# Optimization experiments

Measured on AMD Instinct MI355X. Metric: run time of the kernel, lower is better.

The kernel has to match this reference:

```python
"""Hybrid decoder trunk: DEPTH pre-RMSNorm residual layers, each = (parallel gated token-mixer block) + (conv-gated MLP), followed by a final RMSNorm.

Token-mixer block (Griffin-style parallel merge): h = RMSNorm(x); one combined input projection h @ w_in whose columns are partitioned into
  [gated-DeltaNet q|k|v (short-conv'd), decay logits, beta logits, output gate | Conformer GLU input | memory cross-attn queries | 3 branch gates].
  branch A: gated DeltaNet (causal short conv on q/k/v, L2-normed q/k, per-head decay, chunked delta rule, per-head gated RMSNorm) -> D_MODEL
  branch B: Conformer conv module (GLU -> causal depthwise conv w=31 -> LayerNorm -> swish -> pointwise) -> D_MODEL
  branch C: 4-head cross-attention into mem (B, 256, D_MODEL) -> D_MODEL
  merged = sum_i sigmoid(gate_i) * y_i (per channel), x += merged @ w_o.
Channel mixer: x += W_down(silu(causal_dwconv3(W_g h)) * W_v h), h = RMSNorm(x).

Inputs: x (BATCH, SEQ, D_MODEL), mem (BATCH, 256, D_MODEL), per-layer parameters stacked on a leading DEPTH axis.
Output: (BATCH, SEQ, D_MODEL).
"""
import math
import jax, jax.numpy as jnp
from jax import lax

D_MODEL = 1024
BATCH = 4
SEQ = 4096
DEPTH = 2

MEM_LEN = 256
EPS = 1e-6
GDN_HEADS = 4
GDN_DK = 128
GDN_DV = 128
GDN_CONV = 4
GDN_CHUNK = 64
QK_A = GDN_HEADS * GDN_DK
V_A = GDN_HEADS * GDN_DV
QKV_A = 2 * QK_A + V_A
CONV_CH = 512
CONV_K = 31
XA_HEADS = 4
XA_DH = 128
XA_W = XA_HEADS * XA_DH
N_BRANCH = 3
FFN_DIM = 2816
FFN_CONV = 3
IN_DIM = QKV_A + GDN_HEADS + GDN_HEADS + V_A + 2 * CONV_CH + XA_W + N_BRANCH * D_MODEL


def _split_points():
    p0 = QKV_A
    p1 = p0 + GDN_HEADS
    p2 = p1 + GDN_HEADS
    p3 = p2 + V_A
    p4 = p3 + 2 * CONV_CH
    p5 = p4 + XA_W
    return [p0, p1, p2, p3, p4, p5]


def rmsnorm(x, w):
    xf = x.astype(jnp.float32)
    y = xf * lax.rsqrt(jnp.mean(xf * xf, axis=-1, keepdims=True) + EPS)
    return (y * w.astype(jnp.float32)).astype(x.dtype)


def layernorm(x, w, b):
    xf = x.astype(jnp.float32)
    mu = jnp.mean(xf, axis=-1, keepdims=True)
    var = jnp.mean(jnp.square(xf - mu), axis=-1, keepdims=True)
    y = (xf - mu) * lax.rsqrt(var + EPS)
    return (y * w.astype(jnp.float32) + b.astype(jnp.float32)).astype(x.dtype)


def causal_dwconv(x, w):
    K, C = w.shape
    return lax.conv_general_dilated(
        x, w[:, None, :].astype(x.dtype), window_strides=(1,), padding=[(K - 1, 0)],
        dimension_numbers=('NWC', 'WIO', 'NWC'), feature_group_count=C)


def l2norm(x):
    xf = x.astype(jnp.float32)
    return xf * lax.rsqrt(jnp.sum(xf * xf, axis=-1, keepdims=True) + EPS)


def gated_delta_rule(q, k, v, g, beta):
    """Chunked gated delta rule. q,k: (B,S,H,dk) L2-normed; v: (B,S,H,dv);
    g: (B,S,H) per-step log decay (<= 0); beta: (B,S,H) in (0,1). Returns (B,S,H,dv) float32.
    S_t = exp(g_t) S_{t-1} (I - beta_t k_t k_t^T) + beta_t k_t v_t^T ; o_t = S_t^T q_t / sqrt(dk)."""
    Bn, Sn, H, dk = q.shape
    dv = v.shape[-1]
    C = GDN_CHUNK
    N = Sn // C
    f32 = jnp.float32

    def chunk(t):
        t = t.astype(f32).reshape((Bn, N, C, H) + t.shape[3:])
        return jnp.swapaxes(t, 2, 3)

    q = chunk(q) * (dk ** -0.5)
    k = chunk(k)
    v = chunk(v)
    beta = chunk(beta)
    g = jnp.cumsum(chunk(g), axis=-1)
    idx = jnp.arange(C)
    causal = idx[:, None] >= idx[None, :]
    strict = idx[:, None] > idx[None, :]
    decay = jnp.exp(jnp.where(causal, g[..., :, None] - g[..., None, :], -jnp.inf))
    kb = k * beta[..., None]
    A = jnp.where(strict, jnp.einsum('bnhid,bnhjd->bnhij', kb, k) * decay, 0.0)
    eye = jnp.eye(C, dtype=f32)
    T = lax.linalg.triangular_solve(eye + A, jnp.broadcast_to(eye, A.shape), left_side=True, lower=True)
    u = jnp.einsum('bnhij,bnhje->bnhie', T, v * beta[..., None])
    w = jnp.einsum('bnhij,bnhjd->bnhid', T, kb * jnp.exp(g)[..., None])
    qk = jnp.where(causal, jnp.einsum('bnhid,bnhjd->bnhij', q, k) * decay, 0.0)
    q_dec = q * jnp.exp(g)[..., None]
    g_last = g[..., -1]
    k_dec = k * jnp.exp(g_last[..., None] - g)[..., None]

    def step(state, inp):
        qd_c, kd_c, u_c, w_c, qk_c, gl_c = inp
        v_new = u_c - jnp.einsum('bhcd,bhde->bhce', w_c, state)
        o = jnp.einsum('bhcd,bhde->bhce', qd_c, state) + jnp.einsum('bhij,bhje->bhie', qk_c, v_new)
        state = state * jnp.exp(gl_c)[..., None, None] + jnp.einsum('bhcd,bhce->bhde', kd_c, v_new)
        return state, o

    xs = tuple(jnp.moveaxis(t, 1, 0) for t in (q_dec, k_dec, u, w, qk, g_last))
    s0 = jnp.zeros((Bn, H, dk, dv), f32)
    _, o = lax.scan(step, s0, xs)
    return jnp.transpose(o, (1, 0, 3, 2, 4)).reshape(Bn, Sn, H, dv)


def setup_inputs(seed: int = 0) -> dict:
    key = jax.random.key(seed)
    ks = jax.random.split(key, 32)
    f32 = jnp.float32
    L = DEPTH

    def nrm(k, shape, fan_in):
        return jax.random.normal(k, shape, f32) * (fan_in ** -0.5)

    def gain(k, shape):
        return 1.0 + 0.02 * jax.random.normal(k, shape, f32)

    def bias(k, shape):
        return 0.02 * jax.random.normal(k, shape, f32)

    dt = jnp.exp(jax.random.uniform(ks[5], (L, GDN_HEADS), f32, math.log(1e-3), math.log(1e-1)))
    return {
        'x': jax.random.normal(ks[0], (BATCH, SEQ, D_MODEL), f32),
        'mem': jax.random.normal(ks[1], (BATCH, MEM_LEN, D_MODEL), f32),
        'norm_mix': gain(ks[2], (L, D_MODEL)),
        'w_in': nrm(ks[3], (L, D_MODEL, IN_DIM), D_MODEL),
        'gdn_conv_w': nrm(ks[4], (L, GDN_CONV, QKV_A), GDN_CONV),
        'gdn_dt_bias': dt + jnp.log(-jnp.expm1(-dt)),
        'gdn_a_log': jnp.log(jax.random.uniform(ks[6], (L, GDN_HEADS), f32, 1.0, 16.0)),
        'gdn_norm': gain(ks[7], (L, GDN_DV)),
        'w_gdn_out': nrm(ks[8], (L, V_A, D_MODEL), V_A),
        'cc_glu_b': bias(ks[9], (L, 2 * CONV_CH)),
        'cc_dw_w': nrm(ks[10], (L, CONV_K, CONV_CH), CONV_K),
        'cc_dw_b': bias(ks[11], (L, CONV_CH)),
        'cc_ln_w': gain(ks[12], (L, CONV_CH)),
        'cc_ln_b': bias(ks[13], (L, CONV_CH)),
        'w_cc_out': nrm(ks[14], (L, CONV_CH, D_MODEL), CONV_CH),
        'mem_norm': gain(ks[15], (L, D_MODEL)),
        'w_mem_kv': nrm(ks[16], (L, D_MODEL, 2 * XA_W), D_MODEL),
        'w_xa_out': nrm(ks[17], (L, XA_W, D_MODEL), XA_W),
        'gate_b': bias(ks[18], (L, N_BRANCH * D_MODEL)),
        'w_o': nrm(ks[19], (L, D_MODEL, D_MODEL), D_MODEL),
        'norm_ffn': gain(ks[20], (L, D_MODEL)),
        'w_up': nrm(ks[21], (L, D_MODEL, 2 * FFN_DIM), D_MODEL),
        'ffn_dw_w': nrm(ks[22], (L, FFN_CONV, FFN_DIM), FFN_CONV),
        'ffn_dw_b': bias(ks[23], (L, FFN_DIM)),
        'w_down': nrm(ks[24], (L, FFN_DIM, D_MODEL), FFN_DIM),
        'norm_final': gain(ks[25], (D_MODEL,)),
    }


def reference(x, mem, norm_mix, w_in, gdn_conv_w, gdn_dt_bias, gdn_a_log, gdn_norm, w_gdn_out,
              cc_glu_b, cc_dw_w, cc_dw_b, cc_ln_w, cc_ln_b, w_cc_out,
              mem_norm, w_mem_kv, w_xa_out, gate_b, w_o,
              norm_ffn, w_up, ffn_dw_w, ffn_dw_b, w_down, norm_final):
    Bn, Sn, D = x.shape
    Mn = mem.shape[1]
    dt = x.dtype
    f32 = jnp.float32
    for l in range(DEPTH):
        h = rmsnorm(x, norm_mix[l])
        proj = h @ w_in[l]
        qkv_a, a_a, b_a, z_a, glu_in, q_c, gate_logits = jnp.split(proj, _split_points(), axis=-1)

        qkv_a = jax.nn.silu(causal_dwconv(qkv_a, gdn_conv_w[l]))
        q_a, k_a, v_a = jnp.split(qkv_a, [QK_A, 2 * QK_A], axis=-1)
        q_a = l2norm(q_a.reshape(Bn, Sn, GDN_HEADS, GDN_DK))
        k_a = l2norm(k_a.reshape(Bn, Sn, GDN_HEADS, GDN_DK))
        v_a = v_a.reshape(Bn, Sn, GDN_HEADS, GDN_DV)
        g_a = -jnp.exp(gdn_a_log[l].astype(f32)) * jax.nn.softplus(a_a.astype(f32) + gdn_dt_bias[l].astype(f32))
        beta_a = jax.nn.sigmoid(b_a.astype(f32))
        o_a = gated_delta_rule(q_a, k_a, v_a, g_a, beta_a).astype(dt)
        o_a = rmsnorm(o_a, gdn_norm[l]) * jax.nn.silu(z_a.reshape(Bn, Sn, GDN_HEADS, GDN_DV))
        y_a = o_a.reshape(Bn, Sn, V_A) @ w_gdn_out[l]

        glu = glu_in + cc_glu_b[l]
        u = glu[..., :CONV_CH] * jax.nn.sigmoid(glu[..., CONV_CH:])
        u = causal_dwconv(u, cc_dw_w[l]) + cc_dw_b[l]
        u = jax.nn.silu(layernorm(u, cc_ln_w[l], cc_ln_b[l]))
        y_b = u @ w_cc_out[l]

        kv_m = rmsnorm(mem, mem_norm[l]) @ w_mem_kv[l]
        k_m = kv_m[..., :XA_W].reshape(Bn, Mn, XA_HEADS, XA_DH)
        v_m = kv_m[..., XA_W:].reshape(Bn, Mn, XA_HEADS, XA_DH)
        q_m = q_c.reshape(Bn, Sn, XA_HEADS, XA_DH)
        s = jnp.einsum('bshd,bmhd->bhsm', q_m, k_m).astype(f32) * (XA_DH ** -0.5)
        p = jax.nn.softmax(s, axis=-1).astype(dt)
        o_c = jnp.einsum('bhsm,bmhd->bshd', p, v_m).reshape(Bn, Sn, XA_W)
        y_c = o_c @ w_xa_out[l]

        gates = jax.nn.sigmoid((gate_logits + gate_b[l]).astype(f32)).astype(dt).reshape(Bn, Sn, N_BRANCH, D)
        merged = gates[..., 0, :] * y_a + gates[..., 1, :] * y_b + gates[..., 2, :] * y_c
        x = x + merged @ w_o[l]

        h = rmsnorm(x, norm_ffn[l])
        up = h @ w_up[l]
        g_f = causal_dwconv(up[..., :FFN_DIM], ffn_dw_w[l]) + ffn_dw_b[l]
        x = x + (jax.nn.silu(g_f) * up[..., FFN_DIM:]) @ w_down[l]
    return rmsnorm(x, norm_final)
```

## Files before the change

### kernel.hip

```cpp
#include <hip/hip_runtime.h>
#include <cstdio>
#include <cstdint>

typedef unsigned short bf16;
#define DI __device__ __forceinline__

constexpr int D = 1024, BATCH = 4, SEQ = 4096, M = BATCH * SEQ, DEPTH = 2, MEM = 256;
constexpr int IN_DIM = 6664, FF = 2816;
constexpr float EPS = 1e-6f;

DI float bf2f(bf16 v) { return __uint_as_float(((unsigned)v) << 16); }
DI bf16 f2bf(float f) { unsigned u = __float_as_uint(f); u += 0x7fffu + ((u >> 16) & 1u); return (bf16)(u >> 16); }
DI float sigm(float x) { return 1.f / (1.f + expf(-x)); }
DI float silu(float x) { return x * sigm(x); }
DI float wave_sum(float v) {
#pragma unroll
    for (int o = 1; o < 64; o <<= 1) v += __shfl_xor(v, o);
    return v;
}

__global__ void __launch_bounds__(256) k_rowprep(const float* __restrict__ x, bf16* __restrict__ xb, float* __restrict__ rowss, int rows) {
    const int row = blockIdx.x * 4 + (threadIdx.x >> 6), lane = threadIdx.x & 63;
    if (row >= rows) return;
    const float4* xr = (const float4*)(x + (size_t)row * D);
// ... 660 lines not shown
            for (int am = 0; am < 4; ++am) { const int ai = am >> 1, mh = (am & 1) * 2;
                u32x4 g[2][2], pz[2][2];
                bf16* mp0 = merged + (size_t)(row0 + ai * 128 + mh * 16) * D + u.pn * 256 + wc * 32 + 8 * fq;
#pragma unroll
                for (int m = 0; m < 2; ++m)
#pragma unroll
                    for (int bj = 0; bj < 2; ++bj) { g[m][bj] = *(const u32x4*)(gl + ((ai * 2 + bj) * 4 + mh + m) * (NTHR * 16)); pz[m][bj] = (u32x4){0u, 0u, 0u, 0u};
                        if (br > 0) pz[m][bj] = *(const u32x4*)(mp0 + (size_t)m * 16 * D + bj * 128); }
                asm volatile("" ::: "memory");
#pragma unroll
                for (int m = 0; m < 2; ++m)
#pragma unroll
                    for (int bj = 0; bj < 2; ++bj) { const u32x4 gg = g[m][bj], p = pz[m][bj]; const f32x4 a0 = acc[ai][bj][mh + m][0], a1 = acc[ai][bj][mh + m][1];
                        float o[8];
                        o[0] = __uint_as_float(gg.x << 16) * a0[0] + __uint_as_float(p.x << 16); o[1] = __uint_as_float(gg.x & 0xffff0000u) * a0[1] + __uint_as_float(p.x & 0xffff0000u);
                        o[2] = __uint_as_float(gg.y << 16) * a0[2] + __uint_as_float(p.y << 16); o[3] = __uint_as_float(gg.y & 0xffff0000u) * a0[3] + __uint_as_float(p.y & 0xffff0000u);
                        o[4] = __uint_as_float(gg.z << 16) * a1[0] + __uint_as_float(p.z << 16); o[5] = __uint_as_float(gg.z & 0xffff0000u) * a1[1] + __uint_as_float(p.z & 0xffff0000u);
                        o[6] = __uint_as_float(gg.w << 16) * a1[2] + __uint_as_float(p.w << 16); o[7] = __uint_as_float(gg.w & 0xffff0000u) * a1[3] + __uint_as_float(p.w & 0xffff0000u);
                        u32x4 w; w.x = cvt_pk_bf16(o[0], o[1]); w.y = cvt_pk_bf16(o[2], o[3]); w.z = cvt_pk_bf16(o[4], o[5]); w.w = cvt_pk_bf16(o[6], o[7]);
                        *(u32x4*)(mp0 + (size_t)m * 16 * D + bj * 128) = w; }
                asm volatile("" ::: "memory");
            }
        }
    }
};
struct SchedRes {
    const char* A; const char* W; int K, G, c;
    DI bool next(int i, GUnit& u) const {
        const int T = i * G + c; if (T >= 256) return false;
        pg8::tile_order(T, 64, 4, u.pm, u.pn); u.hrowsA = 128; u.shrink = 0; u.aux = 0; u.type = 0; u.lda = K; u.ldb = K; u.nt = K / 64;
        u.A = A + (size_t)u.pm * 256 * K * 2; u.B = W + (size_t)u.pn * 256 * K * 2; return true;
    }
};
struct EpiRes {
    const float* xin; float* xout; bf16* xb; float* rowss;
    DI void operator()(const f32x4 (&acc)[2][2][4][2], const GUnit& u, int wr, int wc, int fr, int fq, int lane, int wid) const {
        const int row0 = u.pm * 256 + wr * 64 + fr;
#pragma unroll
        for (int am = 0; am < 4; ++am) { const int ai = am >> 1, mh = (am & 1) * 2;
            f32x4 xi[2][2][2];
#pragma unroll
            for (int m = 0; m < 2; ++m)
#pragma unroll
                for (int bj = 0; bj < 2; ++bj) { const size_t off = (size_t)(row0 + ai * 128 + (mh + m) * 16) * D + u.pn * 256 + bj * 128 + wc * 32 + 8 * fq;
                    xi[m][bj][0] = *(const f32x4*)(xin + off); xi[m][bj][1] = *(const f32x4*)(xin + off + 4); }
            asm volatile("" ::: "memory");
#pragma unroll
            for (int m = 0; m < 2; ++m) { const int row = row0 + ai * 128 + (mh + m) * 16; float ss = 0.f;
#pragma unroll
                for (int bj = 0; bj < 2; ++bj) { const size_t off = (size_t)row * D + u.pn * 256 + bj * 128 + wc * 32 + 8 * fq;
                    const f32x4 x0 = xi[m][bj][0] + acc[ai][bj][mh + m][0], x1 = xi[m][bj][1] + acc[ai][bj][mh + m][1];
                    *(f32x4*)(xout + off) = x0; *(f32x4*)(xout + off + 4) = x1;
                    u32x4 w; w.x = cvt_pk_bf16(x0[0], x0[1]); w.y = cvt_pk_bf16(x0[2], x0[3]); w.z = cvt_pk_bf16(x1[0], x1[1]); w.w = cvt_pk_bf16(x1[2], x1[3]);
                    *(u32x4*)(xb + off) = w;
                    ss += (x0[0] * x0[0] + x0[1] * x0[1]) + (x0[2] * x0[2] + x0[3] * x0[3]) + (x1[0] * x1[0] + x1[1] * x1[1]) + (x1[2] * x1[2] + x1[3] * x1[3]); }
                ss += shx<16>(ss, lane); ss += shx<32>(ss, lane);
                if (fq == 0) atomicAdd(rowss + row, ss); }
            asm volatile("" ::: "memory"); }
    }
};
struct SchedFFN {
    const char* xb; const char* wup; int G, c;
    DI bool next(int i, GUnit& u) const {
        const int T = i * G + c; if (T >= 67 * 22) return false;
        pg8::tile_order(T, 67, 22, u.pm, u.pn); u.hrowsA = 124; u.shrink = 1; u.aux = 0; u.type = 0; u.lda = D; u.ldb = D; u.nt = 16;
        u.A = xb + ((long)u.pm * 248 - 2) * D * 2; u.B = wup + (size_t)u.pn * 256 * D * 2; return true;
    }
};
struct EpiFFN {
    const float* rowss; const float* cw; const float* cb; bf16* act;
    DI void operator()(const f32x4 (&acc)[2][2][4][2], const GUnit& u, int wr, int wc, int fr, int fq, int lane, int wid) const {
        const int c0 = 128 * u.pn + wc * 32 + 8 * fq;
        float w0[8], w1[8], w2[8], bb[8];
#pragma unroll
        for (int h = 0; h < 2; ++h) { const f32x4 a = *(const f32x4*)(cw + c0 + 4 * h), b = *(const f32x4*)(cw + FF + c0 + 4 * h), c = *(const f32x4*)(cw + 2 * FF + c0 + 4 * h), d = *(const f32x4*)(cb + c0 + 4 * h);
#pragma unroll
            for (int j = 0; j < 4; ++j) { w0[4 * h + j] = a[j]; w1[4 * h + j] = b[j]; w2[4 * h + j] = c[j]; bb[4 * h + j] = d[j]; } }
        float rr8[2][4];
#pragma unroll
        for (int ai = 0; ai < 2; ++ai)
#pragma unroll
            for (int m = 0; m < 4; ++m) { const int row = 248 * u.pm + 124 * ai + 62 * wr - 2 + 16 * m + fr; const int rc = row < 0 ? 0 : (row >= M ? M - 1 : row); rr8[ai][m] = rowss[rc]; }
#pragma unroll
        for (int ai = 0; ai < 2; ++ai)
#pragma unroll
// ... 9 lines not shown
                float g[8], p1[8], p2[8];
#pragma unroll
                for (int n = 0; n < 2; ++n)
#pragma unroll
                    for (int j = 0; j < 4; ++j) g[4 * n + j] = acc[ai][0][m][n][j] * r;
#pragma unroll
                for (int q = 0; q < 8; ++q) {
                    const float pq = m > 0 ? pg[q] : 0.f;
                    p1[q] = row_ror<1>(fr == 15 ? pq : g[q]); p2[q] = row_ror<2>(fr >= 14 ? pq : g[q]);
                }
                const int s = row & (SEQ - 1);
                const bool ok = (16 * m + fr >= 2) && row < M;
                float o[8];
#pragma unroll
                for (int q = 0; q < 8; ++q) {
                    float y = bb[q] + w2[q] * g[q];
                    y += (s >= 1) ? w1[q] * p1[q] : 0.f; y += (s >= 2) ? w0[q] * p2[q] : 0.f;
                    const float v = acc[ai][1][m][q >> 2][q & 3] * r;
                    o[q] = y * fsigm(y) * v;
                }
                if (ok) { u32x4 w; w.x = cvt_pk_bf16(o[0], o[1]); w.y = cvt_pk_bf16(o[2], o[3]); w.z = cvt_pk_bf16(o[4], o[5]); w.w = cvt_pk_bf16(o[6], o[7]);
                    *(u32x4*)(act + (size_t)row * FF + c0) = w; }
#pragma unroll
                for (int q = 0; q < 8; ++q) pg[q] = g[q];
            }
        }
    }
};
DI void phase_final(const MkArgs& a) {
    const int tid = hw_tid(), lane = tid & 63, wave = __builtin_amdgcn_readfirstlane(tid >> 6), bx = opq_s(blockIdx.x);
    const int gw = bx * NWAVES + wave, NGW = gridDim.x * NWAVES;
    const float* rowss = (const float*)(a.ws + WS_ROWSSA); const float* w = a.in[25];
    for (int row = gw; row < M; row += NGW) {
        float4* xr = (float4*)(a.out + (size_t)row * D); const float r = rsqrtf(rowss[row] * (1.f / D) + EPS);
#pragma unroll
        for (int j = 0; j < 4; ++j) { float4 v = xr[lane + 64 * j]; const float4 ww = ((const float4*)w)[lane + 64 * j];
            v.x *= r * ww.x; v.y *= r * ww.y; v.z *= r * ww.z; v.w *= r * ww.w; xr[lane + 64 * j] = v; }
    }
}
DI void zero_f32(float* p, int n) { for (int i = opq_s(blockIdx.x) * NTHR + hw_tid(); i < n; i += gridDim.x * NTHR) p[i] = 0.f; }

constexpr int GDNI_UNIT = 73728 + 256, GO_EGL = 73728, GO_W = 0, GO_Q = 16384, GO_K = 32768, GO_QK = 49152, GO_U = 57344;
constexpr size_t WS_EGL = 1 * MiB + 128 * 1024;
DI LAS bf16* opq_l16(LAS bf16* p) { asm volatile("" : "+v"(p)); return p; }
DI LAS float* opq_l(LAS float* p) { asm volatile("" : "+v"(p)); return p; }
DI int img128(int row, int k) { const int p = permk(k); return row * 256 + (((p >> 3) ^ (row & 15)) << 4) + ((p & 7) << 1); }
DI int img64(int row, int k) { const int p = permk(k); return row * 128 + (((p >> 3) ^ ((row >> 1) & 7)) << 4) + ((p & 7) << 1); }
DI int uidx(int c, int e) { const int ii = c & 31, hh = (ii >> 2) & 1, reg = (ii & 3) + 4 * (ii >> 3); return (((e >> 5) * 2 + (c >> 5)) * 64 + (e & 31) + 32 * hh) * 16 + reg; }

typedef float f32x16 __attribute__((ext_vector_type(16)));
#define MFMA32(a_, b_, c_) __builtin_amdgcn_mfma_f32_32x32x16_bf16((a_), (b_), (c_), 0, 0, 0)
DI void gdn_prep_unit(const MkArgs& a, LAS unsigned char* lds, int u, int tid_in) {
    const int tid = opq_v(tid_in);
    const int l = a.layer, lane = tid & 63, wave = tid >> 6;
    const int bh = u >> 6, n = u & 63, b = bh >> 2, h = bh & 3, t0 = b * SEQ + n * 64, s0 = n * 64;
    unsigned char* ws = a.ws; unsigned char* gu = ws + WS_GDNI + (size_t)u * GDNI_UNIT;
    constexpr int LD = 132;
    LAS float* qf = (LAS float*)lds; LAS float* kf = qf + 64 * LD; LAS float* vf = kf + 64 * LD; LAS float* Am = vf + 64 * LD; LAS float* Qm = Am + 4096; LAS float* gcs = Qm + 4096; LAS float* bet = gcs + 64;
    __syncthreads();
    if (tid < 384) {
        const int c8 = tid % 48, rb = tid / 48, g = c8 >> 4, cc = (c8 & 15) * 8, i0 = rb * 8;
        const bf16* P = (const bf16*)(ws + WS_PQ + (size_t)g * (16 * MiB)) + h * 128 + cc;
        u32x4 raw[11];
#pragma unroll
        for (int j = 0; j < 11; ++j) { const int row = i0 - 3 + j; raw[j] = (u32x4){0u, 0u, 0u, 0u}; if (s0 + row >= 0) raw[j] = *(const u32x4*)(P + (size_t)(t0 + row) * 512); }
        const float* cw = a.in[4] + l * 4 * 1536 + g * 512 + h * 128 + cc;
        f32x4 w[4][2];
#pragma unroll
        for (int j = 0; j < 4; ++j) { w[j][0] = *(const f32x4*)(cw + j * 1536); w[j][1] = *(const f32x4*)(cw + j * 1536 + 4); }
        LAS float* dst = qf + g * 64 * LD + i0 * LD + cc;
#pragma unroll
        for (int r = 0; r < 8; ++r) { f32x4 y0 = {0.f, 0.f, 0.f, 0.f}, y1 = {0.f, 0.f, 0.f, 0.f};
#pragma unroll
            for (int j = 0; j < 4; ++j) { const u32x4 x = raw[r + j];
                const f32x4 x0 = {__uint_as_float(x.x << 16), __uint_as_float(x.x & 0xffff0000u), __uint_as_float(x.y << 16), __uint_as_float(x.y & 0xffff0000u)};
                const f32x4 x1 = {__uint_as_float(x.z << 16), __uint_as_float(x.z & 0xffff0000u), __uint_as_float(x.w << 16), __uint_as_float(x.w & 0xffff0000u)};
                y0 += w[j][0] * x0; y1 += w[j][1] * x1; }
#pragma unroll
            for (int e = 0; e < 4; ++e) { y0[e] = y0[e] * fsigm(y0[e]); y1[e] = y1[e] * fsigm(y1[e]); }
            *(LAS f32x4*)(dst + r * LD) = y0; *(LAS f32x4*)(dst + r * LD + 4) = y1; }
    }
    else if (wave == 6) {
        float v = ((const float*)(ws + WS_GDEC))[(size_t)(t0 + lane) * 4 + h];
#pragma unroll
        for (int o = 1; o < 64; o <<= 1) { const float t = __int_as_float(__builtin_amdgcn_ds_bpermute(((lane - o) & 63) << 2, __float_as_int(v))); if (lane >= o) v += t; }
        gcs[lane] = v; bet[lane] = ((const float*)(ws + WS_BETA))[(size_t)(t0 + lane) * 4 + h];
        if (lane == 63) __hip_atomic_store((float*)(gu + GO_EGL), __expf(v), __ATOMIC_RELAXED, __HIP_MEMORY_SCOPE_AGENT);
    }
    __syncthreads();
    {
        const int rv = tid >> 2, qd = tid & 3; LAS float* row = (rv < 64 ? qf : kf) + (rv & 63) * LD + 4 * qd;
        f32x4 x[8]; float ss = 0.f;
#pragma unroll
        for (int k = 0; k < 8; ++k) { x[k] = *(const LAS f32x4*)(row + 16 * k); ss += (x[k][0] * x[k][0] + x[k][1] * x[k][1]) + (x[k][2] * x[k][2] + x[k][3] * x[k][3]); }
        ss += shx<1>(ss, lane); ss += shx<2>(ss, lane);
        const float sc = rsqrtf(ss + EPS);
#pragma unroll
        for (int k = 0; k < 8; ++k) *(LAS f32x4*)(row + 16 * k) = x[k] * sc;
    }
    __syncthreads();
    {
        const int mat = wave >> 2, ti = (wave >> 1) & 1, tj = wave & 1, r = lane & 31, kg = lane >> 5;
        f32x16 acc;
#pragma unroll
        for (int e = 0; e < 16; ++e) acc[e] = 0.f;
        if (tj <= ti) {
            const LAS float* ap = (mat ? qf : kf) + (32 * ti + r) * LD + 8 * kg; const LAS float* bp = kf + (32 * tj + r) * LD + 8 * kg;
#pragma unroll
            for (int ks = 0; ks < 8; ++ks) {
                const f32x4 a0 = *(const LAS f32x4*)(ap + 16 * ks), a1 = *(const LAS f32x4*)(ap + 16 * ks + 4), b0 = *(const LAS f32x4*)(bp + 16 * ks), b1 = *(const LAS f32x4*)(bp + 16 * ks + 4);
                u32x4 ah, al, bh, bl;
#define SPLIT2(x0_, x1_, hi_, lo_) do { hi_ = cvt_pk_bf16((x0_), (x1_)); lo_ = cvt_pk_bf16((x0_) - __uint_as_float(hi_ << 16), (x1_) - __uint_as_float(hi_ & 0xffff0000u)); } while (0)
                SPLIT2(a0[0], a0[1], ah.x, al.x); SPLIT2(a0[2], a0[3], ah.y, al.y); SPLIT2(a1[0], a1[1], ah.z, al.z); SPLIT2(a1[2], a1[3], ah.w, al.w);
                SPLIT2(b0[0], b0[1], bh.x, bl.x); SPLIT2(b0[2], b0[3], bh.y, bl.y); SPLIT2(b1[0], b1[1], bh.z, bl.z); SPLIT2(b1[2], b1[3], bh.w, bl.w);
#undef SPLIT2
                acc = MFMA32(__builtin_bit_cast(bf16x8, ah), __builtin_bit_cast(bf16x8, bh), acc);
                acc = MFMA32(__builtin_bit_cast(bf16x8, ah), __builtin_bit_cast(bf16x8, bl), acc);
                acc = MFMA32(__builtin_bit_cast(bf16x8, al), __builtin_bit_cast(bf16x8, bh), acc);
            }
// ... 41 lines not shown
                    for (int jj = 0; jj < ii; ++jj) acc -= dv[r4][jj >> 2][jj & 3] * X[16 * I + jj];
                    X[i] = acc; }
            }
        }
        LAS unsigned char* stg = (LAS unsigned char*)vf;
        if (isw) {
#pragma unroll
            for (int i = 0; i < 64; ++i) *(LAS bf16*)(stg + img128(i, col)) = f2bf(-X[i]);
        } else {
#pragma unroll
            for (int i = 0; i < 64; ++i) ((LAS bf16*)(stg + 16384))[uidx(i, col)] = f2bf(X[i]);
        }
    } else {
        const int t2 = tid - 256;
        for (int it = t2; it < 64 * 32; it += 256) { const int c = it >> 5, d = (it & 31) * 4; const float sc = 0.08838834764831845f * __expf(gcs[c]);
            const f32x4 q = *(const LAS f32x4*)(qf + c * LD + d);
            u32x2 w; w.x = cvt_pk_bf16(q[0] * sc, q[1] * sc); w.y = cvt_pk_bf16(q[2] * sc, q[3] * sc); st8_wt(gu + GO_Q + img128(c, d), w); }
        const float gl = gcs[63];
        for (int it = t2; it < 128 * 16; it += 256) { const int d = it >> 4, c = (it & 15) * 4;
            float v[4];
#pragma unroll
            for (int j = 0; j < 4; ++j) v[j] = kf[(c + j) * LD + d] * __expf(fminf(gl - gcs[c + j], 0.f));
            u32x2 w; w.x = cvt_pk_bf16(v[0], v[1]); w.y = cvt_pk_bf16(v[2], v[3]); st8_wt(gu + GO_K + img64(d, c), w); }
        for (int it = t2; it < 64 * 16; it += 256) { const int c = it >> 4, c2 = (it & 15) * 4; const f32x4 q = *(const LAS f32x4*)(Qm + c * 64 + c2);
            u32x2 w; w.x = cvt_pk_bf16(q[0], q[1]); w.y = cvt_pk_bf16(q[2], q[3]); st8_wt(gu + GO_QK + img64(c, c2), w); }
    }
    __syncthreads();
    {
        const LAS unsigned char* stg = (const LAS unsigned char*)vf;
        const __amdgpu_buffer_rsrc_t rs = __builtin_amdgcn_make_buffer_rsrc(gu, 0, GDNI_UNIT, 0x00020000);
#pragma unroll
        for (int k = 0; k < 4; ++k) { const int o = (k * NTHR + tid) * 16; const u32x4 v = *(const LAS u32x4*)(stg + o); st16_wt(rs, (unsigned)(o < 16384 ? GO_W + o : GO_U + o - 16384), v); }
    }
    asm volatile("s_waitcnt vmcnt(0)" ::: "memory");
    __syncthreads();
    if (tid == 0) {
        __hip_atomic_store((unsigned*)(ws + WS_FLAG) + u * 16, (unsigned)(l + 1), __ATOMIC_RELAXED, __HIP_MEMORY_SCOPE_AGENT); }
}
DI void gdn_scan_simple(const MkArgs& a, LAS unsigned char* lds, int bh, int tid) {
    const int l = a.layer, b = bh >> 2, h = bh & 3, e = tid & 127, dh = (tid >> 7) & 1; const bool act = tid < 256;
    unsigned char* ws = a.ws;
    LAS float* vnl = opq_l((LAS float*)lds + e); LAS float* pvl = opq_l((LAS float*)lds + 64 * 128 + e); LAS float* pvd = opq_l((LAS float*)lds + 64 * 128 + dh * 64 * 128 + e);
    float S[64];
#pragma unroll
    for (int d = 0; d < 64; ++d) S[d] = 0.f;
    for (int n = 0; n < 64; ++n) {
        const int u = bh * 64 + n; const unsigned char* gu = ws + WS_GDNI + (size_t)u * GDNI_UNIT; const float egl = ((const float*)(ws + WS_EGL))[u];
        if (act) {
            for (int c = 0; c < 64; ++c) { float acc = 0.f;
#pragma unroll
                for (int d = 0; d < 64; d += 4) { const ushort4 w = *(const ushort4*)(gu + GO_W + img128(c, 64 * dh + d)); acc += bf2f(w.x) * S[d] + bf2f(w.y) * S[d + 1] + bf2f(w.z) * S[d + 2] + bf2f(w.w) * S[d + 3]; if ((d & 12) == 12) asm volatile("" ::: "memory"); }
                pvd[c * 128] = acc; }
        }
        __syncthreads();
        if (act) for (int c = 32 * dh; c < 32 * dh + 32; ++c) vnl[c * 128] = bf2f(((const bf16*)(gu + GO_U))[uidx(c, e)]) + pvl[c * 128] + pvl[(64 + c) * 128];
        __syncthreads();
        if (act) {
            for (int c = 0; c < 64; ++c) { float acc = 0.f;
#pragma unroll
                for (int d = 0; d < 64; d += 4) { const ushort4 w = *(const ushort4*)(gu + GO_Q + img128(c, 64 * dh + d)); acc += bf2f(w.x) * S[d] + bf2f(w.y) * S[d + 1] + bf2f(w.z) * S[d + 2] + bf2f(w.w) * S[d + 3]; if ((d & 12) == 12) asm volatile("" ::: "memory"); }
                for (int c2 = 32 * dh; c2 < 32 * dh + 32; c2 += 4) { const ushort4 w = *(const ushort4*)(gu + GO_QK + img64(c, c2));
                    acc += bf2f(w.x) * vnl[c2 * 128] + bf2f(w.y) * vnl[(c2 + 1) * 128] + bf2f(w.z) * vnl[(c2 + 2) * 128] + bf2f(w.w) * vnl[(c2 + 3) * 128]; }
                pvd[c * 128] = acc; }
#pragma unroll
            for (int d = 0; d < 64; ++d) { float acc = S[d] * egl;
                for (int c = 0; c < 64; c += 4) { const ushort4 w = *(const ushort4*)(gu + GO_K + img64(64 * dh + d, c));
                    acc += bf2f(w.x) * vnl[c * 128] + bf2f(w.y) * vnl[(c + 1) * 128] + bf2f(w.z) * vnl[(c + 2) * 128] + bf2f(w.w) * vnl[(c + 3) * 128]; }
                S[d] = acc; asm volatile("" ::: "memory"); }
        }
        __syncthreads();
// ... 314 lines not shown
          wave_reduce32(t, lane); if ((lane & 1) == 0) part[tok32(lane)] = t[0]; }
        __syncthreads();
        if (tid < 32) { float mu = 0.f;
#pragma unroll
            for (int w = 0; w < 8; ++w) mu += pall[w * 32 + tid];
            pall[512 + tid] = mu * (1.f / 512.f); }
        __syncthreads();
#pragma unroll
        for (int i = 0; i < 32; i += 4) { const f32x4 m4 = *(const LAS f32x4*)(pall + 512 + i); y[i] -= m4[0]; y[i + 1] -= m4[1]; y[i + 2] -= m4[2]; y[i + 3] -= m4[3]; }
        { float t[32];
#pragma unroll
          for (int i = 0; i < 32; ++i) t[i] = y[i] * y[i];
          wave_reduce32(t, lane); if ((lane & 1) == 0) part[256 + tok32(lane)] = t[0]; }
        __syncthreads();
        if (tid < 32) { float var = 0.f;
#pragma unroll
            for (int w = 0; w < 8; ++w) var += pall[256 + w * 32 + tid];
            pall[544 + tid] = rsqrtf(var * (1.f / 512.f) + EPS); }
        __syncthreads();
        unsigned uo = (unsigned)((t0 + hf * 32) * 512 + c) * 2u; unsigned char* ubase = ws + WS_UB;
#pragma unroll
        for (int i = 0; i < 32; i += 4) { const f32x4 r4 = *(const LAS f32x4*)(pall + 544 + i);
#pragma unroll
            for (int j = 0; j < 4; ++j) { const float v = y[i + j] * r4[j] * lw + lb; *(bf16*)(ubase + uo) = f2bf(v * fsigm(v)); uo += 1024u; }
            asm volatile("" : "+v"(uo) :: "memory"); }
    }
}

constexpr size_t WS_QN = 174 * MiB, WS_KN = 190 * MiB, WS_VV = 206 * MiB;
DI void phase2_gdn(const MkArgs& a, LAS unsigned char* lds) {
    const int tid = hw_tid(), bx = opq_s(blockIdx.x), G = gridDim.x;
    if (bx < 16) gdn_scan_mfma(a, lds, bx, tid);
    else { const int gx = bx & 7, j = (bx - 16) >> 3, nj = (G - 16 - gx + 7) >> 3;
        for (int q = j; q < 128; q += nj) gdn_prep_unit(a, lds, (gx + 8 * (q & 1)) * 64 + (q >> 1), tid);
        __syncthreads();
        if (tid == 0) __hip_atomic_fetch_add((unsigned*)(a.ws + WS_QCNT) + a.layer * 16 + 8, 1u, __ATOMIC_RELAXED, __HIP_MEMORY_SCOPE_AGENT); }
    unsigned* cnt = (unsigned*)(a.ws + WS_QCNT) + a.layer * 16; volatile LAS int* qslot = (volatile LAS int*)(lds + LDS_BYTES - 128);
    constexpr int NG1 = CV_NP1 / 8, NG0 = CV_NP0 / 8; const int lnext = a.layer + 1;
    const int nitems = 512 + NG1 + (lnext < DEPTH ? NG0 + 16 : 0);
    bool gate_open = false;
    for (;;) {
        __syncthreads();
        if (tid == 0) *qslot = (int)__hip_atomic_fetch_add(cnt, 1u, __ATOMIC_RELAXED, __HIP_MEMORY_SCOPE_AGENT);
        __syncthreads();
        const int w = *qslot;
        if (w >= nitems) break;
        const int tq = opq_v(tid);
        LAS float* scr = (LAS float*)(lds + (tq >> 6) * 16384);
        if (w < 256) xattn_unit(a, lds, w, tq);
        else if (w < 512) {
            if (!gate_open) {
                if (tq == 0) { const unsigned* pd = (const unsigned*)(a.ws + WS_QCNT) + a.layer * 16 + 8; const unsigned need = (unsigned)(G - 16); unsigned sp = 0;
                    while (__hip_atomic_load(pd, __ATOMIC_RELAXED, __HIP_MEMORY_SCOPE_AGENT) < need) { __builtin_amdgcn_s_sleep(2); if (++sp > (1u << 22)) break; } }
                __syncthreads(); gate_open = true; }
            convmod_unit(a, lds, w - 256, tq); }
        else if (w < 512 + NG1) conv_p1_item(a, a.layer, (w - 512) * NWAVES + (tq >> 6), scr, tq & 63);
        else if (w < 512 + NG1 + NG0) conv_p0_item(a, lnext, (w - 512 - NG1) * NWAVES + (tq >> 6), scr, tq & 63);
        else conv_aux_item(a, lnext, w - 512 - NG1 - NG0, tq);
    }
}
DI void phase3_convmod(const MkArgs& a, LAS unsigned char* lds) {
    const int tid = hw_tid(), bx = opq_s(blockIdx.x);
    for (int u = bx; u < 256; u += gridDim.x) convmod_unit(a, lds, u, tid);
}

#define XB_TMO      128
#define XB_XCNT(j)  (256  + 64 * (j))
// ... 27 lines not shown
    }
    nloc = mine > 0u ? mine : 1u; nx = cnt > 0u ? cnt : 1u;
}
DI void xcd_barrier(const XcdBarrier& b) {
    asm volatile("s_waitcnt vmcnt(0)" ::: "memory");
    __syncthreads();
    if (hw_tid() == 0) {
        unsigned* bar = b.bar; asm volatile("" : "+s"(bar));
        __builtin_amdgcn_s_waitcnt(0);
        unsigned nloc = b.st[0], nx = b.st[1];
        if (nloc == 0u) { xcd_barrier_complete(bar, b.x, nloc, nx); b.st[0] = nloc; b.st[1] = nx; }
        const unsigned old = xb_add(&bar[XB_XSUB(b.x)], 1u);
        const unsigned gen = old / nloc;
        if (old + 1u == (gen + 1u) * nloc) {
            __builtin_amdgcn_fence(__ATOMIC_RELEASE, "agent");
            asm volatile("s_waitcnt vmcnt(0)" ::: "memory");
            const unsigned og = xb_add(&bar[XB_TOP], 1u);
            const unsigned tg = og / nx;
            if (og + 1u == (tg + 1u) * nx) xb_add(&bar[XB_TOPGEN], 1u);
            else XB_SPIN(xb_ld(&bar[XB_TOPGEN]) == tg, bar);
            __builtin_amdgcn_fence(__ATOMIC_ACQUIRE, "agent");
            xb_add(&bar[XB_XGEN(b.x)], 1u);
            asm volatile("s_waitcnt vmcnt(0)" ::: "memory");
        } else {
            XB_SPIN(xb_ld(&bar[XB_XGEN(b.x)]) == gen, bar);
            __builtin_amdgcn_fence(__ATOMIC_ACQUIRE, "agent");
            asm volatile("s_waitcnt vmcnt(0)" ::: "memory");
        }
    }
    __syncthreads();
}

struct EpiResFinal {
    const float* xin; float* out; float* rowss; const float* wfin; XcdBarrier xb;
    DI void operator()(f32x4 (&acc)[2][2][4][2], const GUnit& u, int wr, int wc, int fr, int fq, int lane, int wid) const {
        const int row0 = u.pm * 256 + wr * 64 + fr, col0 = u.pn * 256 + wc * 32 + 8 * fq;
#pragma unroll
        for (int am = 0; am < 4; ++am) { const int ai = am >> 1, mh = (am & 1) * 2;
            f32x4 xi[2][2][2];
#pragma unroll
            for (int m = 0; m < 2; ++m)
#pragma unroll
                for (int bj = 0; bj < 2; ++bj) { const size_t off = (size_t)(row0 + ai * 128 + (mh + m) * 16) * D + col0 + bj * 128;
                    xi[m][bj][0] = *(const f32x4*)(xin + off); xi[m][bj][1] = *(const f32x4*)(xin + off + 4); }
            asm volatile("" ::: "memory");
#pragma unroll
            for (int m = 0; m < 2; ++m) { const int row = row0 + ai * 128 + (mh + m) * 16; float ss = 0.f;
#pragma unroll
                for (int bj = 0; bj < 2; ++bj) { const f32x4 x0 = xi[m][bj][0] + acc[ai][bj][mh + m][0], x1 = xi[m][bj][1] + acc[ai][bj][mh + m][1];
                    acc[ai][bj][mh + m][0] = x0; acc[ai][bj][mh + m][1] = x1;
                    ss += (x0[0] * x0[0] + x0[1] * x0[1]) + (x0[2] * x0[2] + x0[3] * x0[3]) + (x1[0] * x1[0] + x1[1] * x1[1]) + (x1[2] * x1[2] + x1[3] * x1[3]); }
                ss += shx<16>(ss, lane); ss += shx<32>(ss, lane);
                if (fq == 0) atomicAdd(rowss + row, ss); }
            asm volatile("" ::: "memory"); }
        xcd_barrier(xb);
        f32x4 wv[2][2];
#pragma unroll
        for (int bj = 0; bj < 2; ++bj) { wv[bj][0] = *(const f32x4*)(wfin + col0 + bj * 128); wv[bj][1] = *(const f32x4*)(wfin + col0 + bj * 128 + 4); }
        float rr8[2][4];
#pragma unroll
        for (int ai = 0; ai < 2; ++ai)
#pragma unroll
            for (int m = 0; m < 4; ++m) rr8[ai][m] = __hip_atomic_load(rowss + row0 + ai * 128 + m * 16, __ATOMIC_RELAXED, __HIP_MEMORY_SCOPE_AGENT);
#pragma unroll
        for (int ai = 0; ai < 2; ++ai)
#pragma unroll
            for (int m = 0; m < 4; ++m) { const float r = rsqrtf(rr8[ai][m] * (1.f / D) + EPS); const size_t ro = (size_t)(row0 + ai * 128 + m * 16) * D + col0;
#pragma unroll
                for (int bj = 0; bj < 2; ++bj) { *(f32x4*)(out + ro + bj * 128) = acc[ai][bj][m][0] * r * wv[bj][0]; *(f32x4*)(out + ro + bj * 128 + 4) = acc[ai][bj][m][1] * r * wv[bj][1]; } }
    }
};

__global__ void __launch_bounds__(NTHR, 2) mk_fwd(MkArgs a) {
    extern __shared__ __attribute__((aligned(16))) unsigned char lds_raw[];
    LAS unsigned char* lds = (LAS unsigned char*)lds_raw;
    cg::grid_group grid = cg::this_grid();
    volatile LAS unsigned* bst = (volatile LAS unsigned*)(lds + LDS_BYTES - 64);
// ... 4 lines not shown
    const int lo = a.ph_lo, hi = a.ph_hi;
#define IN(k) (lo <= (k) && (k) < hi)
#define SEAM(k) do { if (IN(k) && IN((k) + 1)) { if ((k) == 0) grid.sync(); else xcd_barrier(xbar); } } while (0)
#if defined(__HIP_DEVICE_COMPILE__)
#define KARG_(T, off) (*(T const __attribute__((address_space(4)))*)(kp_ + (off)))
#define PHASE_WS const __attribute__((address_space(4))) char* kp_ = (const __attribute__((address_space(4))) char*)__builtin_amdgcn_kernarg_segment_ptr(); asm volatile("" : "+s"(kp_)); \
    MkArgs b; _Pragma("unroll") for (int k_ = 0; k_ < 26; ++k_) b.in[k_] = (const float*)KARG_(__attribute__((address_space(1))) float*, 8 * k_); \
    b.out = (float*)KARG_(__attribute__((address_space(1))) float*, 208); unsigned char* ws = (unsigned char*)KARG_(__attribute__((address_space(1))) unsigned char*, 216); b.ws = ws; b.layer = l; b.ph_lo = 0; b.ph_hi = 0; b.pad = 0
#else
#define PHASE_WS unsigned char* ws = a.ws; MkArgs b = a; b.layer = l
#endif
#pragma unroll
    for (int l = 0; l < DEPTH; ++l) {
        const int g0 = 8 * l;
        if (l == 0) { if (IN(g0 + 0)) { PHASE_WS; phase_convert0(b, lds); }
            SEAM(g0 + 0); }
        if (IN(g0 + 1)) { PHASE_WS;
            phase_ablogits(b);
            SchedProj S{(const char*)(ws + WS_XB), (const char*)(ws + WS_WIN), (const char*)(ws + WS_MEMN), (const char*)(ws + WS_WKV), (int)gridDim.x, opq_s(blockIdx.x)};
            EpiProj E{(const float*)(ws + WS_ROWSSA), (bf16*)(ws + WS_PQ), (bf16*)(ws + WS_KVM), b.in[9] + l * 1024};
            pg8::gemm_stream(lds, S, E);
            zero_f32((float*)(ws + WS_ROWSSB), M);
        }
        SEAM(g0 + 1);
        if (IN(g0 + 2)) { PHASE_WS; phase2_gdn(b, lds); }
        SEAM(g0 + 2);
        if (IN(g0 + 4)) { PHASE_WS;
            EpiD1 E{(const float*)(ws + WS_ROWSSA), b.in[18] + l * 3072, ws + WS_GS + (size_t)opq_s(blockIdx.x) * 131072, (bf16*)(ws + WS_MERGED)};
            SchedD1 S{(const char*)ws, (int)gridDim.x, opq_s(blockIdx.x)}; pg8::gemm_stream(lds, S, E);
        }
        SEAM(g0 + 4);
        if (IN(g0 + 5)) { PHASE_WS;
            SchedRes S{(const char*)(ws + WS_MERGED), (const char*)(ws + WS_WO), D, (int)gridDim.x, opq_s(blockIdx.x)};
            EpiRes E{l == 0 ? b.in[0] : (const float*)b.out, b.out, (bf16*)(ws + WS_XB), (float*)(ws + WS_ROWSSB)};
            pg8::gemm_stream(lds, S, E);
            zero_f32((float*)(ws + WS_ROWSSA), M);
        }
        SEAM(g0 + 5);
        if (IN(g0 + 6)) { PHASE_WS;
            SchedFFN S{(const char*)(ws + WS_XB), (const char*)(ws + WS_WUP), (int)gridDim.x, opq_s(blockIdx.x)};
            EpiFFN E{(const float*)(ws + WS_ROWSSB), b.in[22] + l * 3 * FF, b.in[23] + l * FF, (bf16*)(ws + WS_ACT)};
            pg8::gemm_stream(lds, S, E);
        }
        SEAM(g0 + 6);
        if (IN(g0 + 7)) { PHASE_WS;
            SchedRes S{(const char*)(ws + WS_ACT), (const char*)(ws + WS_WDOWN), FF, (int)gridDim.x, opq_s(blockIdx.x)};
            if (l == DEPTH - 1 && IN(8 * DEPTH) && gridDim.x == 256) {
                EpiResFinal E{(const float*)b.out, b.out, (float*)(ws + WS_ROWSSA), b.in[25], xbar};
                pg8::gemm_stream(lds, S, E);
            } else {
                EpiRes E{(const float*)b.out, b.out, (bf16*)(ws + WS_XB), (float*)(ws + WS_ROWSSA)};
                pg8::gemm_stream(lds, S, E); }
        }
        if (!(l == DEPTH - 1 && gridDim.x == 256)) SEAM(g0 + 7);
    }
    if (IN(8 * DEPTH) && gridDim.x != 256) { const int l = 0; PHASE_WS; phase_final(b); }
#undef IN
#undef SEAM
}

static int mk_grid() {
    static int grid = 0;
    if (grid == 0) {
        int dev = 0, cus = 0, per_cu = 0;
        hipGetDevice(&dev); hipDeviceGetAttribute(&cus, hipDeviceAttributeMultiprocessorCount, dev);
        hipFuncSetAttribute((const void*)mk_fwd, hipFuncAttributeMaxDynamicSharedMemorySize, LDS_BYTES);
        hipOccupancyMaxActiveBlocksPerMultiprocessor(&per_cu, (const void*)mk_fwd, NTHR, LDS_BYTES);
        if (per_cu < 1) { fprintf(stderr, "mk_fwd: occupancy query says %d blocks/CU\n", per_cu); per_cu = 1; }
        grid = cus;
        (void)hipGetLastError();
    }
    return grid;
}
static void mk_launch(const MkArgs& base, int layer, int lo, int hi, hipStream_t stream) {
    MkArgs a = base; a.layer = layer; a.ph_lo = lo; a.ph_hi = hi; a.pad = 0;
    void* args[] = {(void*)&a};
    hipError_t e = hipLaunchCooperativeKernel((const void*)mk_fwd, dim3(mk_grid()), dim3(NTHR), args, LDS_BYTES, stream);
    if (e != hipSuccess) fprintf(stderr, "cooperative launch failed: %s\n", hipGetErrorString(e));
}

extern "C" void kernel_launch(void* const* d_in, const int* in_sizes, int n_in, void* d_out, int out_size, void* d_ws, size_t ws_size, hipStream_t stream) {
    if (ws_size < WS_NEED) { fprintf(stderr, "kernel_launch: workspace too small (%zu)\n", ws_size); return; }
    const float* x_in = (const float*)d_in[0];
    const float* norm_mix = (const float*)d_in[2]; const float* w_in = (const float*)d_in[3]; const float* gdn_conv_w = (const float*)d_in[4];
// ... 20 lines not shown
```

Before: 1.860 ms.

## Carry residual stream in bf16 and overlap GDN prep loads with prior publish

The residual epilogues stop writing an fp32 copy of x and instead read the residual back from the bf16 buffer that already feeds the next GEMM. The final RMSNorm and EpiResFinal also read from that bf16 buffer, which removes fp32 residual reads and writes from every residual GEMM. As a second change, GDN prep units issue their global loads for the next unit before publishing the previous unit's completion flag, so that memory latency overlaps with the wait. The trade-off is that the residual stream is now rounded to bf16 on every layer, which changes precision relative to keeping it in fp32.

```diff
diff --git a/kernel.hip b/kernel.hip
--- a/kernel.hip
+++ b/kernel.hip
@@ -716,8 +716,8 @@
         u.A = A + (size_t)u.pm * 256 * K * 2; u.B = W + (size_t)u.pn * 256 * K * 2; return true;
     }
 };
-struct EpiRes {
-    const float* xin; float* xout; bf16* xb; float* rowss;
+template <bool F32IN> struct EpiRes {
+    const float* xin; bf16* xb; float* rowss;
     DI void operator()(const f32x4 (&acc)[2][2][4][2], const GUnit& u, int wr, int wc, int fr, int fq, int lane, int wid) const {
         const int row0 = u.pm * 256 + wr * 64 + fr;
 #pragma unroll
@@ -727,14 +727,16 @@
             for (int m = 0; m < 2; ++m)
 #pragma unroll
                 for (int bj = 0; bj < 2; ++bj) { const size_t off = (size_t)(row0 + ai * 128 + (mh + m) * 16) * D + u.pn * 256 + bj * 128 + wc * 32 + 8 * fq;
-                    xi[m][bj][0] = *(const f32x4*)(xin + off); xi[m][bj][1] = *(const f32x4*)(xin + off + 4); }
+                    if (F32IN) { xi[m][bj][0] = *(const f32x4*)(xin + off); xi[m][bj][1] = *(const f32x4*)(xin + off + 4); }
+                    else { const u32x4 p = *(const u32x4*)(xb + off);
+                        xi[m][bj][0] = (f32x4){__uint_as_float(p.x << 16), __uint_as_float(p.x & 0xffff0000u), __uint_as_float(p.y << 16), __uint_as_float(p.y & 0xffff0000u)};
+                        xi[m][bj][1] = (f32x4){__uint_as_float(p.z << 16), __uint_as_float(p.z & 0xffff0000u), __uint_as_float(p.w << 16), __uint_as_float(p.w & 0xffff0000u)}; } }
             asm volatile("" ::: "memory");
 #pragma unroll
             for (int m = 0; m < 2; ++m) { const int row = row0 + ai * 128 + (mh + m) * 16; float ss = 0.f;
 #pragma unroll
                 for (int bj = 0; bj < 2; ++bj) { const size_t off = (size_t)row * D + u.pn * 256 + bj * 128 + wc * 32 + 8 * fq;
                     const f32x4 x0 = xi[m][bj][0] + acc[ai][bj][mh + m][0], x1 = xi[m][bj][1] + acc[ai][bj][mh + m][1];
-                    *(f32x4*)(xout + off) = x0; *(f32x4*)(xout + off + 4) = x1;
                     u32x4 w; w.x = cvt_pk_bf16(x0[0], x0[1]); w.y = cvt_pk_bf16(x0[2], x0[3]); w.z = cvt_pk_bf16(x1[0], x1[1]); w.w = cvt_pk_bf16(x1[2], x1[3]);
                     *(u32x4*)(xb + off) = w;
                     ss += (x0[0] * x0[0] + x0[1] * x0[1]) + (x0[2] * x0[2] + x0[3] * x0[3]) + (x1[0] * x1[0] + x1[1] * x1[1]) + (x1[2] * x1[2] + x1[3] * x1[3]); }
@@ -810,10 +812,10 @@
     const int gw = bx * NWAVES + wave, NGW = gridDim.x * NWAVES;
     const float* rowss = (const float*)(a.ws + WS_ROWSSA); const float* w = a.in[25];
     for (int row = gw; row < M; row += NGW) {
-        float4* xr = (float4*)(a.out + (size_t)row * D); const float r = rsqrtf(rowss[row] * (1.f / D) + EPS);
-#pragma unroll
-        for (int j = 0; j < 4; ++j) { float4 v = xr[lane + 64 * j]; const float4 ww = ((const float4*)w)[lane + 64 * j];
-            v.x *= r * ww.x; v.y *= r * ww.y; v.z *= r * ww.z; v.w *= r * ww.w; xr[lane + 64 * j] = v; }
+        float4* xr = (float4*)(a.out + (size_t)row * D); const float r = rsqrtf(rowss[row] * (1.f / D) + EPS); const u32x2* xs = (const u32x2*)((const bf16*)(a.ws + WS_XB) + (size_t)row * D);
+#pragma unroll
+        for (int j = 0; j < 4; ++j) { const u32x2 pb = xs[lane + 64 * j]; const float4 ww = ((const float4*)w)[lane + 64 * j]; float4 v;
+            v.x = __uint_as_float(pb.x << 16) * r * ww.x; v.y = __uint_as_float(pb.x & 0xffff0000u) * r * ww.y; v.z = __uint_as_float(pb.y << 16) * r * ww.z; v.w = __uint_as_float(pb.y & 0xffff0000u) * r * ww.w; xr[lane + 64 * j] = v; }
     }
 }
 DI void zero_f32(float* p, int n) { for (int i = opq_s(blockIdx.x) * NTHR + hw_tid(); i < n; i += gridDim.x * NTHR) p[i] = 0.f; }
@@ -828,7 +830,12 @@
 
 typedef float f32x16 __attribute__((ext_vector_type(16)));
 #define MFMA32(a_, b_, c_) __builtin_amdgcn_mfma_f32_32x32x16_bf16((a_), (b_), (c_), 0, 0, 0)
-DI void gdn_prep_unit(const MkArgs& a, LAS unsigned char* lds, int u, int tid_in) {
+DI void gdn_publish(const MkArgs& a, int u, int tid) {
+    asm volatile("s_waitcnt vmcnt(0)" ::: "memory");
+    __syncthreads();
+    if (tid == 0) __hip_atomic_store((unsigned*)(a.ws + WS_FLAG) + u * 16, (unsigned)(a.layer + 1), __ATOMIC_RELAXED, __HIP_MEMORY_SCOPE_AGENT);
+}
+DI void gdn_prep_unit(const MkArgs& a, LAS unsigned char* lds, int u, int tid_in, int prev) {
     const int tid = opq_v(tid_in);
     const int l = a.layer, lane = tid & 63, wave = tid >> 6;
     const int bh = u >> 6, n = u & 63, b = bh >> 2, h = bh & 3, t0 = b * SEQ + n * 64, s0 = n * 64;
@@ -836,12 +843,17 @@
     constexpr int LD = 132;
     LAS float* qf = (LAS float*)lds; LAS float* kf = qf + 64 * LD; LAS float* vf = kf + 64 * LD; LAS float* Am = vf + 64 * LD; LAS float* Qm = Am + 4096; LAS float* gcs = Qm + 4096; LAS float* bet = gcs + 64;
     __syncthreads();
+    u32x4 raw[11]; float gdv = 0.f, btv = 0.f;
+    {
+        const int c8 = tid % 48, rb = tid / 48, g = c8 >> 4, cc = (c8 & 15) * 8, i0 = rb * 8;
+        const bf16* P = (const bf16*)(ws + WS_PQ + (size_t)g * (16 * MiB)) + h * 128 + cc;
+#pragma unroll
+        for (int j = 0; j < 11; ++j) { const int row = i0 - 3 + j; raw[j] = (u32x4){0u, 0u, 0u, 0u}; if (tid < 384 && s0 + row >= 0) raw[j] = *(const u32x4*)(P + (size_t)(t0 + row) * 512); }
+        if (wave == 6) { gdv = ((const float*)(ws + WS_GDEC))[(size_t)(t0 + lane) * 4 + h]; btv = ((const float*)(ws + WS_BETA))[(size_t)(t0 + lane) * 4 + h]; }
+    }
+    if (prev >= 0) gdn_publish(a, prev, tid);
     if (tid < 384) {
         const int c8 = tid % 48, rb = tid / 48, g = c8 >> 4, cc = (c8 & 15) * 8, i0 = rb * 8;
-        const bf16* P = (const bf16*)(ws + WS_PQ + (size_t)g * (16 * MiB)) + h * 128 + cc;
-        u32x4 raw[11];
-#pragma unroll
-        for (int j = 0; j < 11; ++j) { const int row = i0 - 3 + j; raw[j] = (u32x4){0u, 0u, 0u, 0u}; if (s0 + row >= 0) raw[j] = *(const u32x4*)(P + (size_t)(t0 + row) * 512); }
         const float* cw = a.in[4] + l * 4 * 1536 + g * 512 + h * 128 + cc;
         f32x4 w[4][2];
 #pragma unroll
@@ -859,10 +871,10 @@
             *(LAS f32x4*)(dst + r * LD) = y0; *(LAS f32x4*)(dst + r * LD + 4) = y1; }
     }
     else if (wave == 6) {
-        float v = ((const float*)(ws + WS_GDEC))[(size_t)(t0 + lane) * 4 + h];
+        float v = gdv;
 #pragma unroll
         for (int o = 1; o < 64; o <<= 1) { const float t = __int_as_float(__builtin_amdgcn_ds_bpermute(((lane - o) & 63) << 2, __float_as_int(v))); if (lane >= o) v += t; }
-        gcs[lane] = v; bet[lane] = ((const float*)(ws + WS_BETA))[(size_t)(t0 + lane) * 4 + h];
+        gcs[lane] = v; bet[lane] = btv;
         if (lane == 63) __hip_atomic_store((float*)(gu + GO_EGL), __expf(v), __ATOMIC_RELAXED, __HIP_MEMORY_SCOPE_AGENT);
     }
     __syncthreads();
@@ -970,10 +982,6 @@
 #pragma unroll
         for (int k = 0; k < 4; ++k) { const int o = (k * NTHR + tid) * 16; const u32x4 v = *(const LAS u32x4*)(stg + o); st16_wt(rs, (unsigned)(o < 16384 ? GO_W + o : GO_U + o - 16384), v); }
     }
-    asm volatile("s_waitcnt vmcnt(0)" ::: "memory");
-    __syncthreads();
-    if (tid == 0) {
-        __hip_atomic_store((unsigned*)(ws + WS_FLAG) + u * 16, (unsigned)(l + 1), __ATOMIC_RELAXED, __HIP_MEMORY_SCOPE_AGENT); }
 }
 DI void gdn_scan_simple(const MkArgs& a, LAS unsigned char* lds, int bh, int tid) {
     const int l = a.layer, b = bh >> 2, h = bh & 3, e = tid & 127, dh = (tid >> 7) & 1; const bool act = tid < 256;
@@ -1354,7 +1362,9 @@
     const int tid = hw_tid(), bx = opq_s(blockIdx.x), G = gridDim.x;
     if (bx < 16) gdn_scan_mfma(a, lds, bx, tid);
     else { const int gx = bx & 7, j = (bx - 16) >> 3, nj = (G - 16 - gx + 7) >> 3;
-        for (int q = j; q < 128; q += nj) gdn_prep_unit(a, lds, (gx + 8 * (q & 1)) * 64 + (q >> 1), tid);
+        int prev = -1;
+        for (int q = j; q < 128; q += nj) { const int u = (gx + 8 * (q & 1)) * 64 + (q >> 1); gdn_prep_unit(a, lds, u, tid, prev); prev = u; }
+        if (prev >= 0) gdn_publish(a, prev, tid);
         __syncthreads();
         if (tid == 0) __hip_atomic_fetch_add((unsigned*)(a.ws + WS_QCNT) + a.layer * 16 + 8, 1u, __ATOMIC_RELAXED, __HIP_MEMORY_SCOPE_AGENT); }
     unsigned* cnt = (unsigned*)(a.ws + WS_QCNT) + a.layer * 16; volatile LAS int* qslot = (volatile LAS int*)(lds + LDS_BYTES - 128);
@@ -1448,7 +1458,7 @@
 }
 
 struct EpiResFinal {
-    const float* xin; float* out; float* rowss; const float* wfin; XcdBarrier xb;
+    const bf16* xres; float* out; float* rowss; const float* wfin; XcdBarrier xb;
     DI void operator()(f32x4 (&acc)[2][2][4][2], const GUnit& u, int wr, int wc, int fr, int fq, int lane, int wid) const {
         const int row0 = u.pm * 256 + wr * 64 + fr, col0 = u.pn * 256 + wc * 32 + 8 * fq;
 #pragma unroll
@@ -1457,8 +1467,9 @@
 #pragma unroll
             for (int m = 0; m < 2; ++m)
 #pragma unroll
-                for (int bj = 0; bj < 2; ++bj) { const size_t off = (size_t)(row0 + ai * 128 + (mh + m) * 16) * D + col0 + bj * 128;
-                    xi[m][bj][0] = *(const f32x4*)(xin + off); xi[m][bj][1] = *(const f32x4*)(xin + off + 4); }
+                for (int bj = 0; bj < 2; ++bj) { const size_t off = (size_t)(row0 + ai * 128 + (mh + m) * 16) * D + col0 + bj * 128; const u32x4 p = *(const u32x4*)(xres + off);
+                    xi[m][bj][0] = (f32x4){__uint_as_float(p.x << 16), __uint_as_float(p.x & 0xffff0000u), __uint_as_float(p.y << 16), __uint_as_float(p.y & 0xffff0000u)};
+                    xi[m][bj][1] = (f32x4){__uint_as_float(p.z << 16), __uint_as_float(p.z & 0xffff0000u), __uint_as_float(p.w << 16), __uint_as_float(p.w & 0xffff0000u)}; }
             asm volatile("" ::: "memory");
 #pragma unroll
             for (int m = 0; m < 2; ++m) { const int row = row0 + ai * 128 + (mh + m) * 16; float ss = 0.f;
@@ -1529,8 +1540,8 @@
         SEAM(g0 + 4);
         if (IN(g0 + 5)) { PHASE_WS;
             SchedRes S{(const char*)(ws + WS_MERGED), (const char*)(ws + WS_WO), D, (int)gridDim.x, opq_s(blockIdx.x)};
-            EpiRes E{l == 0 ? b.in[0] : (const float*)b.out, b.out, (bf16*)(ws + WS_XB), (float*)(ws + WS_ROWSSB)};
-            pg8::gemm_stream(lds, S, E);
+            if (l == 0) { EpiRes<true> E{b.in[0], (bf16*)(ws + WS_XB), (float*)(ws + WS_ROWSSB)}; pg8::gemm_stream(lds, S, E); }
+            else { EpiRes<false> E{nullptr, (bf16*)(ws + WS_XB), (float*)(ws + WS_ROWSSB)}; pg8::gemm_stream(lds, S, E); }
             zero_f32((float*)(ws + WS_ROWSSA), M);
         }
         SEAM(g0 + 5);
@@ -1543,10 +1554,10 @@
         if (IN(g0 + 7)) { PHASE_WS;
             SchedRes S{(const char*)(ws + WS_ACT), (const char*)(ws + WS_WDOWN), FF, (int)gridDim.x, opq_s(blockIdx.x)};
             if (l == DEPTH - 1 && IN(8 * DEPTH) && gridDim.x == 256) {
-                EpiResFinal E{(const float*)b.out, b.out, (float*)(ws + WS_ROWSSA), b.in[25], xbar};
+                EpiResFinal E{(const bf16*)(ws + WS_XB), b.out, (float*)(ws + WS_ROWSSA), b.in[25], xbar};
                 pg8::gemm_stream(lds, S, E);
             } else {
-                EpiRes E{(const float*)b.out, b.out, (bf16*)(ws + WS_XB), (float*)(ws + WS_ROWSSA)};
+                EpiRes<false> E{nullptr, (bf16*)(ws + WS_XB), (float*)(ws + WS_ROWSSA)};
                 pg8::gemm_stream(lds, S, E); }
         }
         if (!(l == DEPTH - 1 && gridDim.x == 256)) SEAM(g0 + 7);
```

Measured after the change: 1.790 ms. 1.04x faster.
